# Kernel tuning notes

Hardware: AMD Instinct MI355X
Metric: run time of the kernel (lower is better)

## Reference

```python
import jax, jax.numpy as jnp
from jax import lax

D_MODEL = 1024
BATCH = 32
SEQ = 256
DEPTH = 2
DEC_BATCH = 8
DEC_SEQ = 1024
PAST_LEN = 256

GRID_W = 64
CONV_DIM = 512
CONV_K = 3
NA_HEADS = 8
NA_HD = 64
NA_WIN_R = 8
NA_WIN_C = 16
MLA_HEADS = 8
MLA_NOPE = 64
MLA_ROPE = 32
MLA_V = 64
Q_LORA = 256
KV_LORA = 128
FFN_DIM = 2816
N_BRANCH = 3
N_MOD = 9
ROPE_BASE = 10000.0
EPS = 1e-6
Q_BLOCK = 128
NEG_INF = -1e30
MLA_SCALE = (MLA_NOPE + MLA_ROPE) ** -0.5
NA_SCALE = NA_HD ** -0.5
IN_SPLITS = (CONV_DIM, CONV_DIM, CONV_DIM,
             NA_HEADS * NA_HD, NA_HEADS * NA_HD, NA_HEADS * NA_HD,
             Q_LORA, KV_LORA, MLA_ROPE,
             D_MODEL, D_MODEL, D_MODEL)
IN_DIM = 3 * CONV_DIM + 3 * NA_HEADS * NA_HD + Q_LORA + KV_LORA + MLA_ROPE + N_BRANCH * D_MODEL


def rmsnorm(x, g):
    xf = x.astype(jnp.float32)
    y = xf * lax.rsqrt(jnp.mean(xf * xf, axis=-1, keepdims=True) + EPS)
    return (y * g.astype(jnp.float32)).astype(x.dtype)


def modulate(h, shift, scale):
    return h * (1 + scale) + shift


def swiglu(h, w_gate, w_up, w_down):
    return (jax.nn.silu(h @ w_gate) * (h @ w_up)) @ w_down


def split_cols(u, sizes):
    out, off = [], 0
    for n in sizes:
        out.append(u[..., off:off + n])
        off += n
    return out


def to_heads(t, n_heads):
    b, s, _ = t.shape
    return t.reshape(b, s, n_heads, -1).transpose(0, 2, 1, 3)


def from_heads(t):
    b, h, s, d = t.shape
    return t.transpose(0, 2, 1, 3).reshape(b, s, h * d)


def short_conv(u, w, bias):
    s = u.shape[1]
    pad = CONV_K // 2
    up = jnp.pad(u, ((0, 0), (pad, pad), (0, 0)))
    y = bias
    for i in range(CONV_K):
        y = y + up[:, i:i + s] * w[i]
    return y


def axial_rope(x, rows, cols):
    half = MLA_ROPE // 2
    nf = half // 2
    inv = 1.0 / (ROPE_BASE ** (jnp.arange(nf, dtype=jnp.float32) / nf))

    def rot(xh, pos):
        ang = pos.astype(jnp.float32)[:, None] * inv[None, :]
        cos = jnp.cos(ang).astype(x.dtype)
        sin = jnp.sin(ang).astype(x.dtype)
        x1, x2 = xh[..., :nf], xh[..., nf:]
        return jnp.concatenate([x1 * cos - x2 * sin, x1 * sin + x2 * cos], axis=-1)

    return jnp.concatenate([rot(x[..., :half], rows), rot(x[..., half:], cols)], axis=-1)


def attend_blocked(q, k, v, scale):
    b, h, sq, d = q.shape
    nb = sq // Q_BLOCK
    qb = q.reshape(b, h, nb, Q_BLOCK, d).transpose(2, 0, 1, 3, 4)

    def one(qi):
        s = jnp.einsum('bhqd,bhkd->bhqk', qi, k).astype(jnp.float32) * scale
        p = jax.nn.softmax(s, axis=-1).astype(v.dtype)
        return jnp.einsum('bhqk,bhkd->bhqd', p, v)

    o = lax.map(one, qb)
    return o.transpose(1, 2, 0, 3, 4).reshape(b, h, sq, v.shape[-1])


def neighbourhood_attention(q, k, v, k_ctx, v_ctx, rpb):
    b, h, s, hd = q.shape
    rows = s // GRID_W
    kr = min(NA_WIN_R, rows)
    r = jnp.arange(rows)
    col = jnp.arange(GRID_W)
    row_idx = jnp.clip(r - kr // 2, 0, rows - kr)[:, None] + jnp.arange(kr)[None, :]
    col_start = jnp.clip(col - NA_WIN_C // 2, 0, GRID_W - NA_WIN_C)
    col_rel = col[None, :] - col_start[:, None]
    col_in = (col_rel >= 0) & (col_rel < NA_WIN_C)
    dr = row_idx - r[:, None] + (NA_WIN_R - 1)
    dc = jnp.clip(col[None, :] - col[:, None] + (NA_WIN_C - 1), 0, 2 * NA_WIN_C - 2)
    bias = rpb[:, dr[:, None, :, None], dc[None, :, None, :]].astype(jnp.float32)
    qg = q.reshape(b, h, rows, GRID_W, hd)
    kg = k.reshape(b, h, rows, GRID_W, hd)[:, :, row_idx]
    vg = v.reshape(b, h, rows, GRID_W, hd)[:, :, row_idx]
    s_loc = jnp.einsum('bhrqd,bhrikd->bhrqik', qg, kg).astype(jnp.float32) * NA_SCALE + bias[None]
    s_loc = jnp.where(col_in[:, None, :], s_loc, NEG_INF)
    s_loc = s_loc.reshape(b, h, rows, GRID_W, kr * GRID_W)
    s_ctx = jnp.einsum('bhrqd,bhpd->bhrqp', qg, k_ctx).astype(jnp.float32) * NA_SCALE
    prob = jax.nn.softmax(jnp.concatenate([s_loc, s_ctx], axis=-1), axis=-1).astype(v.dtype)
    p_loc = prob[..., :kr * GRID_W].reshape(b, h, rows, GRID_W, kr, GRID_W)
    p_ctx = prob[..., kr * GRID_W:]
    o = (jnp.einsum('bhrqik,bhrikd->bhrqd', p_loc, vg)
         + jnp.einsum('bhrqp,bhpd->bhrqd', p_ctx, v_ctx))
    return o.reshape(b, h, s, hd)


def mla_expand(c_kv, k_r, w_ukv):
    kv = to_heads(c_kv @ w_ukv, MLA_HEADS)
    k_nope, v = kv[..., :MLA_NOPE], kv[..., MLA_NOPE:]
    b, h, s, _ = k_nope.shape
    k_rope = jnp.broadcast_to(k_r[:, None], (b, h, s, MLA_ROPE))
    return jnp.concatenate([k_nope, k_rope], axis=-1), v


def layer(x, mod, p, ctx=None):
    s = x.shape[1]
    m = lambda i: mod[:, :, i]
    ng = p['norm_g']
    h = modulate(rmsnorm(x, ng[0]), m(0), m(1))
    x = x + 0.5 * m(2) * swiglu(h, p['w_ffn1_gate'], p['w_ffn1_up'], p['w_ffn1_down'])
    h = modulate(rmsnorm(x, ng[1]), m(3), m(4))
    (b_g, c_g, x_c, q_na, k_na, v_na, c_q, c_kv, k_r,
     g_conv, g_na, g_mla) = split_cols(h @ p['w_in'], IN_SPLITS)
    y_conv = b_g * short_conv(c_g * x_c, p['conv_w'], p['conv_b'])
    q_na, k_na, v_na = to_heads(q_na, NA_HEADS), to_heads(k_na, NA_HEADS), to_heads(v_na, NA_HEADS)
    q_m = to_heads(rmsnorm(c_q, p['mla_qnorm']) @ p['w_uq'], MLA_HEADS)
    c_kv = rmsnorm(c_kv, p['mla_kvnorm'])
    if ctx is None:
        o_na = attend_blocked(q_na, k_na, v_na, NA_SCALE)
        k_m, v_m = mla_expand(c_kv, k_r, p['w_ukv'])
        o_m = attend_blocked(q_m, k_m, v_m, MLA_SCALE)
        new = (k_na, v_na, c_kv, k_r)
    else:
        ck_na, cv_na, cc_kv, ck_r = ctx
        o_na = neighbourhood_attention(q_na, k_na, v_na, ck_na, cv_na, p['na_rpb'])
        t = jnp.arange(s)
        rows, cols = t // GRID_W, t % GRID_W
        q_m = jnp.concatenate([q_m[..., :MLA_NOPE], axial_rope(q_m[..., MLA_NOPE:], rows, cols)], axis=-1)
        k_lat, v_lat = mla_expand(c_kv, axial_rope(k_r, rows, cols), p['w_ukv'])
        k_ctx, v_ctx = mla_expand(cc_kv, ck_r, p['w_ukv'])
        o_m = attend_blocked(q_m, jnp.concatenate([k_ctx, k_lat], axis=2),
                             jnp.concatenate([v_ctx, v_lat], axis=2), MLA_SCALE)
        new = None
    z = (jax.nn.sigmoid(g_conv) * (y_conv @ p['w_conv_out'])
         + jax.nn.sigmoid(g_na) * (from_heads(o_na) @ p['w_na_out'])
         + jax.nn.sigmoid(g_mla) * (from_heads(o_m) @ p['w_mla_out']))
    x = x + m(5) * (z @ p['w_o'])
    h = modulate(rmsnorm(x, ng[2]), m(6), m(7))
    x = x + 0.5 * m(8) * swiglu(h, p['w_ffn2_gate'], p['w_ffn2_up'], p['w_ffn2_down'])
    return x, new


def setup_inputs(seed: int = 0) -> dict:
    key = jax.random.key(seed)
    ks = jax.random.split(key, 32)
    f32 = jnp.float32

    def nrm(k, shape, scale):
        return jax.random.normal(k, shape, f32) * scale

    D, L, F = D_MODEL, DEPTH, FFN_DIM
    return {
        'x_prompt': nrm(ks[0], (BATCH, SEQ, D), 1.0),
        'x_sample': nrm(ks[1], (DEC_BATCH, DEC_SEQ, D), 1.0),
        'cache_na_k': nrm(ks[2], (DEC_BATCH, L, NA_HEADS, PAST_LEN, NA_HD), 1.0),
        'cache_na_v': nrm(ks[3], (DEC_BATCH, L, NA_HEADS, PAST_LEN, NA_HD), 1.0),
        'cache_mla_ckv': nrm(ks[4], (DEC_BATCH, L, PAST_LEN, KV_LORA), 1.0),
        'cache_mla_krope': nrm(ks[5], (DEC_BATCH, L, PAST_LEN, MLA_ROPE), 1.0),
        'c': nrm(ks[6], (DEC_BATCH, D), 1.0),
        'c_ctx': nrm(ks[7], (D,), 1.0),
        'w_ada': nrm(ks[8], (L, D, N_MOD * D), 0.3 * D ** -0.5),
        'b_ada': nrm(ks[9], (L, N_MOD * D), 0.01),
        'norm_g': 1.0 + nrm(ks[10], (L, 3, D), 0.02),
        'w_ffn1_gate': nrm(ks[11], (L, D, F), D ** -0.5),
        'w_ffn1_up': nrm(ks[12], (L, D, F), D ** -0.5),
        'w_ffn1_down': nrm(ks[13], (L, F, D), F ** -0.5),
        'w_ffn2_gate': nrm(ks[14], (L, D, F), D ** -0.5),
        'w_ffn2_up': nrm(ks[15], (L, D, F), D ** -0.5),
        'w_ffn2_down': nrm(ks[16], (L, F, D), F ** -0.5),
        'w_in': nrm(ks[17], (L, D, IN_DIM), D ** -0.5),
        'conv_w': nrm(ks[18], (L, CONV_K, CONV_DIM), CONV_K ** -0.5),
        'conv_b': nrm(ks[19], (L, CONV_DIM), 0.01),
        'na_rpb': nrm(ks[20], (L, NA_HEADS, 2 * NA_WIN_R - 1, 2 * NA_WIN_C - 1), 0.1),
        'mla_qnorm': 1.0 + nrm(ks[21], (L, Q_LORA), 0.02),
        'w_uq': nrm(ks[22], (L, Q_LORA, MLA_HEADS * (MLA_NOPE + MLA_ROPE)), Q_LORA ** -0.5),
        'mla_kvnorm': 1.0 + nrm(ks[23], (L, KV_LORA), 0.02),
        'w_ukv': nrm(ks[24], (L, KV_LORA, MLA_HEADS * (MLA_NOPE + MLA_V)), KV_LORA ** -0.5),
        'w_conv_out': nrm(ks[25], (L, CONV_DIM, D), CONV_DIM ** -0.5),
        'w_na_out': nrm(ks[26], (L, NA_HEADS * NA_HD, D), (NA_HEADS * NA_HD) ** -0.5),
        'w_mla_out': nrm(ks[27], (L, MLA_HEADS * MLA_V, D), (MLA_HEADS * MLA_V) ** -0.5),
        'w_o': nrm(ks[28], (L, D, D), D ** -0.5),
        'final_g': 1.0 + nrm(ks[29], (D,), 0.02),
    }


def reference(x_prompt, x_sample, cache_na_k, cache_na_v, cache_mla_ckv, cache_mla_krope, c, c_ctx,
              w_ada, b_ada, norm_g, w_ffn1_gate, w_ffn1_up, w_ffn1_down, w_ffn2_gate, w_ffn2_up, w_ffn2_down,
              w_in, conv_w, conv_b, na_rpb, mla_qnorm, w_uq, mla_kvnorm, w_ukv,
              w_conv_out, w_na_out, w_mla_out, w_o, final_g):
    xp, xs = x_prompt, x_sample
    new_k, new_v, new_ckv, new_kr = [], [], [], []
    for l in range(DEPTH):
        p = dict(norm_g=norm_g[l], w_ffn1_gate=w_ffn1_gate[l], w_ffn1_up=w_ffn1_up[l], w_ffn1_down=w_ffn1_down[l],
                 w_ffn2_gate=w_ffn2_gate[l], w_ffn2_up=w_ffn2_up[l], w_ffn2_down=w_ffn2_down[l],
                 w_in=w_in[l], conv_w=conv_w[l], conv_b=conv_b[l], na_rpb=na_rpb[l],
                 mla_qnorm=mla_qnorm[l], w_uq=w_uq[l], mla_kvnorm=mla_kvnorm[l], w_ukv=w_ukv[l],
                 w_conv_out=w_conv_out[l], w_na_out=w_na_out[l], w_mla_out=w_mla_out[l], w_o=w_o[l])
        mod_ctx = (jax.nn.silu(c_ctx) @ w_ada[l] + b_ada[l]).reshape(1, 1, N_MOD, D_MODEL)
        mod_lat = (jax.nn.silu(c) @ w_ada[l] + b_ada[l]).reshape(-1, 1, N_MOD, D_MODEL)
        xp, (k_na, v_na, ckv, kr) = layer(xp, mod_ctx, p)
        xs, _ = layer(xs, mod_lat, p, (cache_na_k[:, l], cache_na_v[:, l], cache_mla_ckv[:, l], cache_mla_krope[:, l]))
        new_k.append(k_na)
        new_v.append(v_na)
        new_ckv.append(ckv)
        new_kr.append(kr)
    y_prompt = rmsnorm(xp, final_g)
    y_sample = rmsnorm(xs, final_g)
    return (y_prompt, y_sample, jnp.stack(new_k, axis=1), jnp.stack(new_v, axis=1),
            jnp.stack(new_ckv, axis=1), jnp.stack(new_kr, axis=1))
```

## Files before the change

kernel.hip:

```cpp
#include <hip/hip_runtime.h>
#include <hip/hip_cooperative_groups.h>
#include <cstdio>
#include <cstdint>
namespace cg = cooperative_groups;

#define LAS __attribute__((address_space(3)))
typedef unsigned short bf16_t;
typedef short bf16x8 __attribute__((ext_vector_type(8)));
typedef short s16x4 __attribute__((ext_vector_type(4)));
typedef float f32x4 __attribute__((ext_vector_type(4)));
typedef float f32x2 __attribute__((ext_vector_type(2)));
typedef unsigned u32x4 __attribute__((ext_vector_type(4)));
typedef unsigned u32x2 __attribute__((ext_vector_type(2)));

constexpr int D = 1024, FF = 2816, M = 16384, MP = 8192, NL = 2;
constexpr int UN = 6656;
constexpr int UC_BG = 0, UC_CG = 512, UC_XC = 1024, UC_QNA = 1536, UC_KNA = 2048, UC_VNA = 2560, UC_CQ = 3072, UC_CKV = 3328, UC_KR = 3456, UC_G = 3584;
constexpr int UC_QM = 0;
constexpr int UC_ONA = UC_QNA;
constexpr int UC_OM = UC_XC;
constexpr int UC_YC = UC_CQ;
constexpr int UC_Z = UC_KNA;
constexpr float EPS = 1e-6f;
constexpr float LOG2E = 1.4426950408889634f;
// ... 418 lines not shown
                        const u32x4 ga = gA[mm][bj], gb = gB[mm][bj];
#pragma unroll
                        for (int q = 0; q < 4; ++q) {
                            f[2 * q] = (1.f + en(bf_lo(gb[q]))) * __builtin_amdgcn_rcpf(1.f + en(bf_lo(ga[q])));
                            f[2 * q + 1] = (1.f + en(bf_hi(gb[q]))) * __builtin_amdgcn_rcpf(1.f + en(bf_hi(ga[q])));
                        }
                    } else {
                        const u32x4 ga = gA[mm][bj];
#pragma unroll
                        for (int q = 0; q < 4; ++q) { f[2 * q] = __builtin_amdgcn_rcpf(1.f + en(bf_lo(ga[q]))); f[2 * q + 1] = __builtin_amdgcn_rcpf(1.f + en(bf_hi(ga[q]))); }
                    }
#pragma unroll
                    for (int n = 0; n < 2; ++n)
#pragma unroll
                        for (int j = 0; j < 4; ++j) acc[ai][bj][m][n][j] *= f[n * 4 + j];
                    if (seg == 2) {
                        const f32x4 v0 = acc[ai][bj][m][0], v1 = acc[ai][bj][m][1];
                        u32x4 w; w.x = cvt_pk_bf16(v0[0], v0[1]); w.y = cvt_pk_bf16(v0[2], v0[3]); w.z = cvt_pk_bf16(v1[0], v1[1]); w.w = cvt_pk_bf16(v1[2], v1[3]);
                        *(u32x4*)(ur + UC_Z + col) = w;
                    }
                }
            }
          }
    }
};

struct AttnSeg { unsigned k1, k2, v; int ldk1, ldk2, ldv, nkeys; };

template <int DQK, bool NAL>
__device__ __forceinline__ void attn_unit(LAS unsigned char* lds, const int tid, const unsigned char* wsb, const bf16_t* Q, int ldq, bf16_t* O, int ldo, const AttnSeg s0, const AttnSeg s1,
                                          float sc_log2, int qrow0, int rb0, const float* rpb_h) {
    constexpr int KSTR = (DQK + 8) * 2, VSTR = 144, CPR = DQK / 8, NKS = DQK / 32, NQ = 2;
    const int w = __builtin_amdgcn_readfirstlane(tid >> 6), lane = tid & 63, fr = lane & 15, fq = lane >> 4;
    LAS float* biasL = (LAS float*)(lds + 49152);
    __syncthreads();
    if (NAL) { for (int i = tid; i < 15 * 31; i += 512) biasL[i] = rpb_h[i] * LOG2E; }
    bf16x8 qf[NQ][NKS];
#pragma unroll
    for (int qi = 0; qi < NQ; ++qi) { const bf16_t* qr = Q + (size_t)(32 * w + 16 * qi + fr) * ldq + fq * 8;
#pragma unroll
      for (int ks = 0; ks < NKS; ++ks) qf[qi][ks] = *(const bf16x8*)(qr + ks * 32); }
    f32x4 ot[NQ][4];
    float mrun[NQ], lsum[NQ];
#pragma unroll
    for (int qi = 0; qi < NQ; ++qi) { unsigned ni_ = 0xff800000u, z_ = 0u; asm volatile("" : "+v"(ni_), "+v"(z_));
        mrun[qi] = __builtin_bit_cast(float, ni_); lsum[qi] = __builtin_bit_cast(float, z_);
#pragma unroll
        for (int c = 0; c < 4; ++c) ot[qi][c] = (f32x4){0.f, 0.f, 0.f, 0.f}; }
    const int T0 = s0.nkeys >> 6, T = T0 + (s1.nkeys >> 6);
    const int kr0 = tid / CPR, kc0 = tid % CPR;
    const int kr1 = (tid + 512) / CPR, kc1 = (tid + 512) % CPR;
    const bool has2 = (DQK == 96) && (tid < 256);
    const int vr = tid >> 3, vc = tid & 7;
    u32x4 rk0[4], rk1[4], rv[4];
#pragma unroll
    for (int s_ = 0; s_ < 4; ++s_) rk1[s_] = (u32x4){0u, 0u, 0u, 0u};
    const unsigned pa0 = (kc0 < 8) ? s0.k1 + (unsigned)(kr0 * s0.ldk1 + kc0 * 8) * 2u : s0.k2 + (unsigned)(kr0 * s0.ldk2 + (kc0 - 8) * 8) * 2u;
    const unsigned pb0 = (kc0 < 8) ? s1.k1 + (unsigned)(kr0 * s1.ldk1 + kc0 * 8) * 2u : s1.k2 + (unsigned)(kr0 * s1.ldk2 + (kc0 - 8) * 8) * 2u;
    const unsigned sa0 = (unsigned)((kc0 < 8) ? s0.ldk1 : s0.ldk2) * 128u, sb0 = (unsigned)((kc0 < 8) ? s1.ldk1 : s1.ldk2) * 128u;
    const unsigned pa1 = (kc1 < 8) ? s0.k1 + (unsigned)(kr1 * s0.ldk1 + kc1 * 8) * 2u : s0.k2 + (unsigned)(kr1 * s0.ldk2 + (kc1 - 8) * 8) * 2u;
    const unsigned pb1 = (kc1 < 8) ? s1.k1 + (unsigned)(kr1 * s1.ldk1 + kc1 * 8) * 2u : s1.k2 + (unsigned)(kr1 * s1.ldk2 + (kc1 - 8) * 8) * 2u;
    const unsigned sa1 = (unsigned)((kc1 < 8) ? s0.ldk1 : s0.ldk2) * 128u, sb1 = (unsigned)((kc1 < 8) ? s1.ldk1 : s1.ldk2) * 128u;
    const unsigned pav = s0.v + (unsigned)(vr * s0.ldv + vc * 8) * 2u, pbv = s1.v + (unsigned)(vr * s1.ldv + vc * 8) * 2u;
    const unsigned sav = (unsigned)s0.ldv * 128u, sbv = (unsigned)s1.ldv * 128u;
#define ATT_LOAD(ti, S_) do { const bool f_ = (ti) < T0; const unsigned t_ = (unsigned)(f_ ? (ti) : (ti) - T0); \
        rk0[S_] = *(const u32x4*)(wsb + (size_t)((f_ ? pa0 : pb0) + t_ * (f_ ? sa0 : sb0))); \
        if (has2) rk1[S_] = *(const u32x4*)(wsb + (size_t)((f_ ? pa1 : pb1) + t_ * (f_ ? sa1 : sb1))); \
        rv[S_] = *(const u32x4*)(wsb + (size_t)((f_ ? pav : pbv) + t_ * (f_ ? sav : sbv))); } while (0)
#pragma unroll
    for (int s_ = 0; s_ < 4; ++s_) { if (s_ < T) ATT_LOAD(s_, s_); }
    const int qrow = qrow0 + (w >> 1);
    const int qc0 = ((32 * w) & 63) + fr;
    const int bstart = min(max(qrow - 4, 0), 8);
    int dcv[NQ][16]; unsigned vmask[NQ];
#pragma unroll
    for (int qi = 0; qi < NQ; ++qi) {
        vmask[qi] = 0u;
        if (NAL) {
            const int qcol = qc0 + 16 * qi, cs = min(max(qcol - 8, 0), 48);
#pragma unroll
            for (int i = 0; i < 16; ++i) {
                const int kcol = 16 * (i >> 2) + 4 * fq + (i & 3), rel = kcol - cs;
                dcv[qi][i] = min(max(kcol - qcol + 15, 0), 30);
                vmask[qi] |= (rel >= 0 && rel < 16) ? (1u << i) : 0u;
            }
        } else {
#pragma unroll
            for (int i = 0; i < 16; ++i) dcv[qi][i] = 0;
        }
    }
#define ATT_BAR() do { asm volatile("s_waitcnt lgkmcnt(0)" ::: "memory"); __builtin_amdgcn_s_barrier(); asm volatile("" ::: "memory"); } while (0)
    {
        *(LAS u32x4*)(lds + kr0 * KSTR + kc0 * 16) = rk0[0];
        if (has2) *(LAS u32x4*)(lds + kr1 * KSTR + kc1 * 16) = rk1[0];
        *(LAS u32x4*)(lds + 13312 + vr * VSTR + vc * 16) = rv[0];
        if (4 < T) ATT_LOAD(4, 0);
        ATT_BAR();
    }
    for (int tb = 0; tb < T; tb += 4) {
#pragma unroll
      for (int s_ = 0; s_ < 4; ++s_) {
        const int ti = tb + s_;
        if (ti >= T) break;
        LAS unsigned char* Kt = lds + (s_ & 1) * 24576;
        LAS unsigned char* Vt = Kt + 13312;
        if (ti + 1 < T) {
            LAS unsigned char* Kn = lds + ((s_ + 1) & 1) * 24576;
            *(LAS u32x4*)(Kn + kr0 * KSTR + kc0 * 16) = rk0[(s_ + 1) & 3];
            if (has2) *(LAS u32x4*)(Kn + kr1 * KSTR + kc1 * 16) = rk1[(s_ + 1) & 3];
            *(LAS u32x4*)(Kn + 13312 + vr * VSTR + vc * 16) = rv[(s_ + 1) & 3];
            if (ti + 5 < T) ATT_LOAD(ti + 5, (s_ + 1) & 3);
        }
        const bool local = NAL && (ti >= T0);
        const int krow = rb0 + (ti - T0);
        if (!(local && (krow < bstart || krow >= bstart + 8))) {
        f32x4 st[NQ][4];
#pragma unroll
        for (int kb = 0; kb < 4; ++kb) {
#pragma unroll
            for (int qi = 0; qi < NQ; ++qi) st[qi][kb] = (f32x4){0.f, 0.f, 0.f, 0.f};
#pragma unroll
            for (int ks = 0; ks < NKS; ++ks) {
                const bf16x8 kf = *(const LAS bf16x8*)(Kt + (16 * kb + fr) * KSTR + (32 * ks + 8 * fq) * 2);
#pragma unroll
                for (int qi = 0; qi < NQ; ++qi) st[qi][kb] = __builtin_amdgcn_mfma_f32_16x16x32_bf16(kf, qf[qi][ks], st[qi][kb], 0, 0, 0);
            }
        }
        bf16x8 pa[NQ][2];
#pragma unroll
        for (int qi = 0; qi < NQ; ++qi) {
            float mx = -INFINITY;
            if (local) {
                const LAS float* brow = biasL + (krow - qrow + 7) * 31;
#pragma unroll
                for (int kb = 0; kb < 4; ++kb)
#pragma unroll
                    for (int j = 0; j < 4; ++j) {
                        const float bb = brow[dcv[qi][kb * 4 + j]];
                        const float t = ((vmask[qi] >> (kb * 4 + j)) & 1u) ? st[qi][kb][j] * sc_log2 + bb : -1e30f;
                        st[qi][kb][j] = t; mx = fmaxf(mx, t);
                    }
            } else {
#pragma unroll
                for (int kb = 0; kb < 4; ++kb)
#pragma unroll
// ... 3 lines not shown
            const float mold = mrun[qi], mnew = fmaxf(mold, mx);
            mrun[qi] = mnew;
            float ps = 0.f;
#pragma unroll
            for (int kb = 0; kb < 4; ++kb)
#pragma unroll
                for (int j = 0; j < 4; ++j) { const float p = __builtin_amdgcn_exp2f(st[qi][kb][j] - mnew); st[qi][kb][j] = p; ps += p; }
            if (__builtin_amdgcn_ballot_w64(mnew > mold) != 0ull) {
                const float alpha = __builtin_amdgcn_exp2f(mold - mnew);
                lsum[qi] *= alpha;
#pragma unroll
                for (int c = 0; c < 4; ++c) ot[qi][c] = ot[qi][c] * alpha;
            }
            lsum[qi] += ps;
#pragma unroll
            for (int ks2 = 0; ks2 < 2; ++ks2) {
                u32x4 pw; pw.x = cvt_pk_bf16(st[qi][2 * ks2][0], st[qi][2 * ks2][1]); pw.y = cvt_pk_bf16(st[qi][2 * ks2][2], st[qi][2 * ks2][3]);
                pw.z = cvt_pk_bf16(st[qi][2 * ks2 + 1][0], st[qi][2 * ks2 + 1][1]); pw.w = cvt_pk_bf16(st[qi][2 * ks2 + 1][2], st[qi][2 * ks2 + 1][3]);
                pa[qi][ks2] = __builtin_bit_cast(bf16x8, pw);
            }
        }
#pragma unroll
        for (int ks2 = 0; ks2 < 2; ++ks2)
#pragma unroll
            for (int c = 0; c < 4; ++c) {
                LAS unsigned char* vb = Vt + (32 * ks2 + 4 * fq + (fr >> 2)) * VSTR + (16 * c + 4 * (fr & 3)) * 2;
                const s16x4 v0 = __builtin_amdgcn_ds_read_tr16_b64_v4i16((LAS s16x4*)vb);
                const s16x4 v1 = __builtin_amdgcn_ds_read_tr16_b64_v4i16((LAS s16x4*)(vb + 16 * VSTR));
                bf16x8 vf; vf[0] = v0[0]; vf[1] = v0[1]; vf[2] = v0[2]; vf[3] = v0[3]; vf[4] = v1[0]; vf[5] = v1[1]; vf[6] = v1[2]; vf[7] = v1[3];
#pragma unroll
                for (int qi = 0; qi < NQ; ++qi) ot[qi][c] = __builtin_amdgcn_mfma_f32_16x16x32_bf16(vf, pa[qi][ks2], ot[qi][c], 0, 0, 0);
            }
        }
        ATT_BAR();
      }
    }
#undef ATT_BAR
#undef ATT_LOAD
#pragma unroll
    for (int qi = 0; qi < NQ; ++qi) {
        float l = lsum[qi];
        l += shfl_x(l, 16, lane); l += shfl_x(l, 32, lane);
        const float inv = 1.f / l;
        bf16_t* orow = O + (size_t)(32 * w + 16 * qi + fr) * ldo + 4 * fq;
#pragma unroll
        for (int c = 0; c < 4; ++c) { u32x2 wv; wv.x = cvt_pk_bf16(ot[qi][c][0] * inv, ot[qi][c][1] * inv); wv.y = cvt_pk_bf16(ot[qi][c][2] * inv, ot[qi][c][3] * inv); *(u32x2*)(orow + 16 * c) = wv; }
    }
}

#define XB_TMO      128
#define XB_XCNT(j)  (256  + 64 * (j))
#define XB_XSUB(j)  (1280 + 64 * (j))
#define XB_XGEN(j)  (2304 + 64 * (j))
#define XB_TOP      3328
#define XB_TOPGEN   3392
#define XCD_BAR_WORDS 3456
#define XB_SPIN_CAP (1u << 22)
__device__ __forceinline__ unsigned xb_ld(unsigned* p)              { return __hip_atomic_load(p, __ATOMIC_RELAXED, __HIP_MEMORY_SCOPE_AGENT); }
__device__ __forceinline__ unsigned xb_add(unsigned* p, unsigned v) { return __hip_atomic_fetch_add(p, v, __ATOMIC_RELAXED, __HIP_MEMORY_SCOPE_AGENT); }
__device__ __forceinline__ unsigned xb_xcc_id() { return (unsigned)__builtin_amdgcn_s_getreg((3 << 11) | 20) & 0xFu; }
#define XB_SPIN(cond, bar) do { unsigned _sp = 0; while (cond) { __builtin_amdgcn_s_sleep(1); \
    if ((++_sp & 255u) == 0u) { if (xb_ld(&(bar)[XB_TMO])) break; if (_sp > XB_SPIN_CAP) { atomicAdd(&(bar)[XB_TMO], 1u); break; } } } } while (0)
struct XcdBarrier { unsigned* bar; unsigned x; volatile LAS unsigned* st; };
__device__ __forceinline__ void xcd_barrier_complete(unsigned* bar, unsigned x, unsigned& nloc, unsigned& nx) {
    const unsigned G = gridDim.x;
    unsigned sum, cnt, mine, sp = 0u;
    for (;;) {
// ... 49 lines not shown
    f32x4 v[16];
#pragma unroll
    for (int i = 0; i < 16; ++i) v[i] = okc ? *(const f32x4*)(W + (size_t)(k0 + 4 * i + lr) * N + n0 + lc) : (f32x4){0.f, 0.f, 0.f, 0.f};
#pragma unroll
    for (int i = 0; i < 16; ++i) { LAS float* d = scr + (4 * i + lr) * 65 + lc; d[0] = v[i][0]; d[1] = v[i][1]; d[2] = v[i][2]; d[3] = v[i][3]; }
    asm volatile("s_waitcnt lgkmcnt(0)" ::: "memory");
    if (shp) {
        float shv[9], pacc[9];
#pragma unroll
        for (int mb = 0; mb < 9; ++mb) { shv[mb] = shp[(size_t)mb * 9216 + k0 + lane]; pacc[mb] = 0.f; }
#pragma unroll 8
        for (int kk = 0; kk < 64; ++kk) {
            const float w = scr[kk * 65 + lane];
#pragma unroll
            for (int mb = 0; mb < 9; ++mb) pacc[mb] += __builtin_bit_cast(float, __builtin_amdgcn_readlane(__builtin_bit_cast(int, shv[mb]), kk)) * w;
        }
        const int ng = n0 + lane; int r = ng;
        if (map == 1) r = (ng >> 7) * 256 + (ng & 127); else if (map == 2) r = (ng >> 7) * 256 + 128 + (ng & 127); else if (map == 3) r = ng >= 3488 ? ng + 96 : ng;
        if (ng < N) {
#pragma unroll
            for (int mb = 0; mb < 9; ++mb) unsafeAtomicAdd(swp + (size_t)mb * 6656 + r, pacc[mb]);
        }
    }
    const int c = lane & 7;
#pragma unroll
    for (int j = 0; j < 8; ++j) { const int n = (lane >> 3) + 8 * j; const LAS float* sp = scr + (8 * c) * 65 + n;
        u32x4 o; o.x = cvt_pk_bf16(sp[0 * 65], sp[1 * 65]); o.y = cvt_pk_bf16(sp[2 * 65], sp[3 * 65]); o.z = cvt_pk_bf16(sp[4 * 65], sp[5 * 65]); o.w = cvt_pk_bf16(sp[6 * 65], sp[7 * 65]);
        const int ng = n0 + n; int r = ng;
        if (map == 1) r = (ng >> 7) * 256 + (ng & 127); else if (map == 2) r = (ng >> 7) * 256 + 128 + (ng & 127); else if (map == 3) r = ng >= 3488 ? ng + 96 : ng;
        if (ng < N) *(u32x4*)(WT + (size_t)r * K + k0 + 8 * c) = o; }
    asm volatile("s_waitcnt lgkmcnt(0)" ::: "memory");
}

__global__ void __launch_bounds__(512, 2) fwd_kernel(Params p) {
    extern __shared__ __attribute__((aligned(16))) unsigned char lds_raw[];
    LAS unsigned char* lds = (LAS unsigned char*)lds_raw;
    cg::grid_group grid = cg::this_grid();
    const int G = gridDim.x;
    unsigned char* ws = p.ws;
    float* MOD = (float*)(ws + WS_MOD);
    f32x2* ROPE = (f32x2*)(ws + WS_ROPE);
    bf16_t* WB = (bf16_t*)(ws + WS_W);
    bf16_t* H = (bf16_t*)(ws + WS_H);
    bf16_t* YC = (bf16_t*)(ws + WS_H + HO_YC);
    bf16_t* CQN = (bf16_t*)(ws + WS_H + HO_CQN);
    bf16_t* CKVN = (bf16_t*)(ws + WS_H + HO_CKVN);
    bf16_t* KR = (bf16_t*)(ws + WS_H + HO_KR);
    bf16_t* U = (bf16_t*)(ws + WS_U);
    bf16_t* ACT = U;
    bf16_t* KVX = (bf16_t*)(ws + WS_KVX);
    bf16_t* CK = (bf16_t*)(ws + WS_CK);
    bf16_t* CV = (bf16_t*)(ws + WS_CV);
    float* X = p.out;
    float* SS = (float*)(ws + WS_SS);
    float* SW = (float*)(ws + WS_SW);

    LAS unsigned* stw = (LAS unsigned*)(lds + 139264);
    if (threadIdx.x < 4) stw[threadIdx.x] = 0u;
    __syncthreads();
    unsigned* barw = (unsigned*)(ws + WS_BAR);
    int ph = p.ph_lo;
    const int wave_s = __builtin_amdgcn_readfirstlane(threadIdx.x >> 6);
    const unsigned long long* tab = (const unsigned long long*)(ws + WS_TAB);
    XcdBarrier xb; xb.bar = barw; xb.x = xb_xcc_id(); xb.st = (volatile LAS unsigned*)stw;
    if (threadIdx.x == 0) (void)xb_add(&barw[XB_XCNT(xb.x)], 1u);
    if (ph == 0) {
// ... 74 lines not shown
                f32x4* xr = (f32x4*)(X + (size_t)r * D) + lane;
                const float rstd = rsqrtf(ss[r] * (1.f / D) + EPS);
#pragma unroll
                for (int j = 0; j < 4; ++j) { const f32x4 gv = *((const f32x4*)g + lane + 64 * j); xr[64 * j] = xr[64 * j] * rstd * gv; }
            }
        } else {
            const int l = (ph - 1) / 13, k = (ph - 1) % 13;
            const float* modl = MOD + (size_t)l * 9 * 9216;
            float* SWl = SW + (size_t)l * 27 * 6656;
            if (k == 0) {
                PHASE_IDS();
                if (l == 0) {
                    const float* g = ldptr(tab, 10);
                    for (int r = gw; r < M; r += NGW) {
                        const float* src = r < MP ? ldptr(tab, 0) + (size_t)r * D : ldptr(tab, 1) + (size_t)(r - MP) * D;
                        const f32x4* xr = (const f32x4*)src + lane;
                        const float* mv = modl + (size_t)mod_index(r) * 9216 + 1024;
                        f32x4 v[4]; float s = 0.f;
#pragma unroll
                        for (int j = 0; j < 4; ++j) { v[j] = xr[64 * j]; s += (v[j].x * v[j].x + v[j].y * v[j].y) + (v[j].z * v[j].z + v[j].w * v[j].w); }
                        s = wave_sum(s, lane);
                        if (lane == 0) SS[r] = s;
                        f32x4* xo = (f32x4*)(X + (size_t)r * D) + lane;
                        u32x2* ho = (u32x2*)(H + (size_t)r * D) + lane;
#pragma unroll
                        for (int j = 0; j < 4; ++j) {
                            xo[64 * j] = v[j];
                            const f32x4 gv = *((const f32x4*)g + lane + 64 * j), sc = *((const f32x4*)mv + lane + 64 * j);
                            const f32x4 h = v[j] * gv * (sc + 1.f);
                            u32x2 o; o.x = cvt_pk_bf16(h[0], h[1]); o.y = cvt_pk_bf16(h[2], h[3]); ho[64 * j] = o;
                        }
                    }
                }
                {
                    LAS float* scr = (LAS float*)(lds + wave * 16640);
                    constexpr int I_F = 16 * 44, I_IN = 16 * 103, I_UQ = 4 * 12, I_UKV = 2 * 16, I_B = 8 * 16, I_O = 16 * 16;
                    constexpr int NIT = 6 * I_F + I_IN + I_UQ + I_UKV + 3 * I_B + I_O;
                    for (int it = gw; it < NIT; it += NGW) {
                        int r = it;
                        if (r < I_F) { transpose_item(ldptr(tab, 11) + (size_t)l * D * FF, D, FF, WB + WO_GU1, 1, scr, r, lane, modl + 0 * 3072, SWl + (size_t)0 * 9 * 6656); continue; } r -= I_F;
                        if (r < I_F) { transpose_item(ldptr(tab, 12) + (size_t)l * D * FF, D, FF, WB + WO_GU1, 2, scr, r, lane, modl + 0 * 3072, SWl + (size_t)0 * 9 * 6656); continue; } r -= I_F;
                        if (r < I_F) { transpose_item(ldptr(tab, 13) + (size_t)l * D * FF, FF, D, WB + WO_D1, 0, scr, r, lane); continue; } r -= I_F;
                        if (r < I_F) { transpose_item(ldptr(tab, 14) + (size_t)l * D * FF, D, FF, WB + WO_GU2, 1, scr, r, lane, modl + 2 * 3072, SWl + (size_t)2 * 9 * 6656); continue; } r -= I_F;
                        if (r < I_F) { transpose_item(ldptr(tab, 15) + (size_t)l * D * FF, D, FF, WB + WO_GU2, 2, scr, r, lane, modl + 2 * 3072, SWl + (size_t)2 * 9 * 6656); continue; } r -= I_F;
                        if (r < I_F) { transpose_item(ldptr(tab, 16) + (size_t)l * D * FF, FF, D, WB + WO_D2, 0, scr, r, lane); continue; } r -= I_F;
                        if (r < I_IN) { transpose_item(ldptr(tab, 17) + (size_t)l * D * 6560, D, 6560, WB + WO_IN, 3, scr, r, lane, modl + 1 * 3072, SWl + (size_t)1 * 9 * 6656); continue; } r -= I_IN;
                        if (r < I_UQ) { transpose_item(ldptr(tab, 22) + (size_t)l * 256 * 768, 256, 768, WB + WO_UQ, 0, scr, r, lane); continue; } r -= I_UQ;
                        if (r < I_UKV) { transpose_item(ldptr(tab, 24) + (size_t)l * 128 * 1024, 128, 1024, WB + WO_UKV, 0, scr, r, lane); continue; } r -= I_UKV;
                        if (r < I_B) { transpose_item(ldptr(tab, 25) + (size_t)l * 512 * D, 512, D, WB + WO_C, 0, scr, r, lane); continue; } r -= I_B;
                        if (r < I_B) { transpose_item(ldptr(tab, 26) + (size_t)l * 512 * D, 512, D, WB + WO_N, 0, scr, r, lane); continue; } r -= I_B;
                        if (r < I_B) { transpose_item(ldptr(tab, 27) + (size_t)l * 512 * D, 512, D, WB + WO_M, 0, scr, r, lane); continue; } r -= I_B;
                        transpose_item(ldptr(tab, 28) + (size_t)l * D * D, D, D, WB + WO_O, 0, scr, r, lane);
                    }
                }
            } else if (k == 1) {
            } else if (k == 2 || k == 11) {
                PHASE_IDS();
                pg8::Gemm g{H, WB + (k == 2 ? WO_GU1 : WO_GU2), D, D, D};
                pg8::StaticOrder S; S.init(M, 5632, G, bid);
                EpiSwiglu E{ACT, SS + (size_t)(3 * l + (k == 2 ? 0 : 2)) * M, SWl + (size_t)(k == 2 ? 0 : 2) * 9 * 6656};
                pg8::gemm_phase<EpiSwiglu>(lds, tid, g, S, E);
            } else if (k == 3 || k == 12 || k == 10) {
                PHASE_IDS();
                pg8::Gemm g;
                if (k == 10) g = pg8::Gemm{U + UC_Z, WB + WO_O, UN, D, D};
                else g = pg8::Gemm{ACT, WB + (k == 3 ? WO_D1 : WO_D2), FF, FF, FF};
                pg8::StaticOrder S; S.init(M, D, G, bid);
                const int w = k == 3 ? 1 : (k == 10 ? 2 : 3);
                const int ln = w == 3 ? l + 1 : l, wn = w == 3 ? 0 : w;
                const bool hasn = ln < NL;
                if (!hasn && G == 256) {
                    EpiResidT<true> E{X, ws, 0.5f, l * 9 * 9216 + 8 * 1024, 3 * l + w, -2, 0};
                    pg8::gemm_phase<EpiResidT<true>>(lds, tid, g, S, E);
                } else {
                    EpiResidT<false> E{X, ws, k == 10 ? 1.0f : 0.5f, l * 9 * 9216 + (k == 3 ? 2 : (k == 10 ? 5 : 8)) * 1024, 3 * l + w,
                               hasn ? (ln * 3 + wn) * D : -1, (hasn ? ln : 0) * 9 * 9216 + (3 * wn + 1) * 1024};
                    pg8::gemm_phase<EpiResidT<false>>(lds, tid, g, S, E);
                }
            } else if (k == 4) {
                PHASE_IDS();
                pg8::Gemm g{H, WB + WO_IN, D, D, D};
                pg8::StaticOrder S; S.init(M, UN, G, bid);
                EpiIn E{U, p.out, l, SS + (size_t)(3 * l + 1) * M, SWl + (size_t)1 * 9 * 6656};
                pg8::gemm_phase<EpiIn>(lds, tid, g, S, E);
            } else if (k == 5) {
                PHASE_IDS();
                const float* cw = ldptr(tab, 18) + (size_t)l * 3 * 512; const float* cbias = ldptr(tab, 19) + (size_t)l * 512;
                const float* qn = ldptr(tab, 21) + (size_t)l * 256; const float* kvn = ldptr(tab, 23) + (size_t)l * 128;
#define PREP_LOAD(R_, X) \
                    const int r##X = (R_); const bf16_t* ur##X = U + (size_t)r##X * UN; \
                    const bool smp##X = r##X >= MP; const int s##X = smp##X ? ((r##X - MP) & 1023) : (r##X & 255); \
                    const bool hasp##X = s##X != 0, hasn##X = smp##X ? (s##X != 1023) : (s##X != 255); \
                    const int c##X = 8 * lane; \
                    const u32x4 bg##X = *(const u32x4*)(ur##X + UC_BG + c##X), cg0##X = *(const u32x4*)(ur##X + UC_CG + c##X), xc0##X = *(const u32x4*)(ur##X + UC_XC + c##X); \
                    u32x4 cgp##X = (u32x4){0u, 0u, 0u, 0u}, xcp##X = cgp##X, cgn##X = cgp##X, xcn##X = cgp##X; \
                    if (hasp##X) { cgp##X = *(const u32x4*)(ur##X - UN + UC_CG + c##X); xcp##X = *(const u32x4*)(ur##X - UN + UC_XC + c##X); } \
                    if (hasn##X) { cgn##X = *(const u32x4*)(ur##X + UN + UC_CG + c##X); xcn##X = *(const u32x4*)(ur##X + UN + UC_XC + c##X); } \
                    const u32x2 vq##X = *(const u32x2*)(ur##X + UC_CQ + 4 * lane); \
                    const unsigned vk##X = *(const unsigned*)(ur##X + UC_CKV + 2 * lane); \
                    const bf16_t vr##X = ur##X[UC_KR + (lane & 31)];
#define PREP_DONE(X) { \
                    u32x4 ycw; \
                    {   float o[8]; \
                        _Pragma("unroll") for (int q = 0; q < 4; ++q) { \
                            _Pragma("unroll") for (int hh = 0; hh < 2; ++hh) { \
                                const int ch = c##X + 2 * q + hh; \
                                const float pb = hh ? bf_hi(bg##X[q]) : bf_lo(bg##X[q]); \
                                const float pc = (hh ? bf_hi(cg0##X[q]) : bf_lo(cg0##X[q])) * (hh ? bf_hi(xc0##X[q]) : bf_lo(xc0##X[q])); \
                                const float pp = (hh ? bf_hi(cgp##X[q]) : bf_lo(cgp##X[q])) * (hh ? bf_hi(xcp##X[q]) : bf_lo(xcp##X[q])); \
                                const float pn = (hh ? bf_hi(cgn##X[q]) : bf_lo(cgn##X[q])) * (hh ? bf_hi(xcn##X[q]) : bf_lo(xcn##X[q])); \
// ... 6 lines not shown
                        const float rstd = 1.f / sqrtf(wave_sum(a0 * a0 + a1 * a1 + a2 * a2 + a3 * a3, lane) * (1.f / 256.f) + EPS); \
                        const f32x4 gq = *(const f32x4*)(qn + 4 * lane); \
                        u32x2 o; o.x = cvt_pk_bf16(a0 * rstd * gq[0], a1 * rstd * gq[1]); o.y = cvt_pk_bf16(a2 * rstd * gq[2], a3 * rstd * gq[3]); \
                        *(u32x2*)(CQN + (size_t)r##X * 256 + 4 * lane) = o; \
                    } \
                    {   const float a0 = bf_lo(vk##X), a1 = bf_hi(vk##X); \
                        const float rstd = 1.f / sqrtf(wave_sum(a0 * a0 + a1 * a1, lane) * (1.f / 128.f) + EPS); \
                        const f32x2 gk = *(const f32x2*)(kvn + 2 * lane); \
                        const float o0 = a0 * rstd * gk.x, o1 = a1 * rstd * gk.y; \
                        *(unsigned*)(CKVN + (size_t)r##X * 128 + 2 * lane) = cvt_pk_bf16(o0, o1); \
                        if (!smp##X) *(f32x2*)(p.out + OUT_CKV + ((size_t)((r##X >> 8) * 2 + l) * 256 + (r##X & 255)) * 128 + 2 * lane) = (f32x2){o0, o1}; \
                    } \
                    {   const int e = lane & 31; \
                        float v = bf1(vr##X); \
                        const float pr = shfl_x(v, 8, lane); \
                        if (smp##X) { \
                            const int pos = (e >= 16) ? (s##X & 63) : (s##X >> 6); \
                            const f32x2 cs = ROPE[pos * 8 + (e & 7)]; \
                            v = (e & 8) ? (pr * cs.y + v * cs.x) : (v * cs.x - pr * cs.y); \
                        } \
                        if (lane < 32) KR[(size_t)r##X * 32 + e] = f2bf(v); \
                    } \
                    *(u32x4*)((bf16_t*)ur##X + UC_YC + 8 * lane) = ycw;     \
                }
                for (int r = gw; r < M; r += 2 * NGW) {
                    const int r2 = r + NGW; const bool two = r2 < M;
                    PREP_LOAD(r, A)
                    PREP_LOAD(two ? r2 : r, B)
                    PREP_DONE(A)
                    if (two) PREP_DONE(B)
                }
#undef PREP_LOAD
#undef PREP_DONE
                for (int r = M + gw; r < M + 2048; r += NGW) {
                    const int idx = r - M, b = idx >> 8, pp = idx & 255;
                    const f32x2 v = *(const f32x2*)(ldptr(tab, 4) + ((size_t)(b * 2 + l) * 256 + pp) * 128 + 2 * lane);
                    *(unsigned*)(CKVN + (size_t)r * 128 + 2 * lane) = cvt_pk_bf16(v.x, v.y);
                    if (lane < 32) KR[(size_t)r * 32 + lane] = f2bf(ldptr(tab, 5)[((size_t)(b * 2 + l) * 256 + pp) * 32 + lane]);
                }
            } else if (k == 6) {
                PHASE_IDS();
                int kq = 256; asm volatile("" : "+s"(kq));
                pg8::Gemm g{CQN, WB + WO_UQ, kq, kq, kq};
                pg8::StaticOrder S; S.init(M, 768, G, bid);
                EpiQ E{U, ROPE};
                pg8::gemm_phase<EpiQ>(lds, tid, g, S, E);
            } else if (k == 7) {
                PHASE_IDS();
                pg8::Gemm g{CKVN, WB + WO_UKV, 128, 128, 128};
                pg8::StaticOrder S; S.init(M + 2048, 1024, G, (bid + 192) % G);
                EpiPlain E{KVX, 1024};
                pg8::gemm_phase<EpiPlain>(lds, tid, g, S, E);
            } else if (k == 8) {
                PHASE_IDS();
                const float sc_na = 0.125f * LOG2E, sc_mla = 0.10206207261596575f * LOG2E;
                const int ona_col = UC_ONA;
                for (int u = bid; u < 1024; u += G) {
                    const int type = u >> 8, v = u & 255;
                    if (type == 0) {
                        const int bh = (v & 7) + 8 * (v >> 5), b = bh >> 3, h = bh & 7, qb = (v >> 3) & 3;
                        const size_t r0 = MP + (size_t)b * 1024, rq = r0 + qb * 256, rc = M + (size_t)b * 256;
                        AttnSeg s0{(unsigned)(WS_KVX + (rc * 1024 + h * 128) * 2), (unsigned)(WS_H + HO_KR + rc * 32 * 2), (unsigned)(WS_KVX + (rc * 1024 + h * 128 + 64) * 2), 1024, 32, 1024, 256};
                        AttnSeg s1{(unsigned)(WS_KVX + (r0 * 1024 + h * 128) * 2), (unsigned)(WS_H + HO_KR + r0 * 32 * 2), (unsigned)(WS_KVX + (r0 * 1024 + h * 128 + 64) * 2), 1024, 32, 1024, 1024};
                        attn_unit<96, false>(lds, tid, ws, U + rq * UN + UC_QM + h * 96, UN, U + rq * UN + UC_OM + h * 64, UN, s0, s1, sc_mla, 0, 0, nullptr);
                    } else if (type == 1) {
                        const int bh = (v & 7) + 8 * (v >> 5), b = bh >> 3, h = bh & 7, qb = (v >> 3) & 3;
                        const size_t r0 = MP + (size_t)b * 1024, rq = r0 + qb * 256;
                        const int qrow0 = 4 * qb, rb0 = min(max(qrow0 - 4, 0), 8), rb1 = min(max(qrow0 + 3 - 4, 0), 8) + 8;
                        const size_t co = ((size_t)((b * 2 + l) * 8 + h) * 256) * 64;
                        AttnSeg s0{(unsigned)(WS_CK + co * 2), (unsigned)(WS_CK + co * 2), (unsigned)(WS_CV + co * 2), 64, 64, 64, 256};
                        const size_t rl = r0 + (size_t)rb0 * 64;
                        AttnSeg s1{(unsigned)(WS_U + (rl * UN + UC_KNA + h * 64) * 2), (unsigned)(WS_U + (rl * UN + UC_KNA + h * 64) * 2), (unsigned)(WS_U + (rl * UN + UC_VNA + h * 64) * 2), UN, UN, UN, (rb1 - rb0) * 64};
                        attn_unit<64, true>(lds, tid, ws, U + rq * UN + UC_QNA + h * 64, UN, U + rq * UN + ona_col + h * 64, UN, s0, s1, sc_na, qrow0, rb0,
                                            ldptr(tab, 20) + (size_t)(l * 8 + h) * 465);
                    } else if (type == 2) {
                        const int b = v >> 3, h = v & 7;
                        const size_t r0 = (size_t)b * 256;
                        AttnSeg s0{(unsigned)(WS_U + (r0 * UN + UC_KNA + h * 64) * 2), (unsigned)(WS_U + (r0 * UN + UC_KNA + h * 64) * 2), (unsigned)(WS_U + (r0 * UN + UC_VNA + h * 64) * 2), UN, UN, UN, 256};
                        AttnSeg s1 = s0; s1.nkeys = 0;
                        attn_unit<64, false>(lds, tid, ws, U + r0 * UN + UC_QNA + h * 64, UN, U + r0 * UN + ona_col + h * 64, UN, s0, s1, sc_na, 0, 0, nullptr);
                    } else {
                        const int b = v >> 3, h = v & 7;
                        const size_t r0 = (size_t)b * 256;
                        AttnSeg s0{(unsigned)(WS_KVX + (r0 * 1024 + h * 128) * 2), (unsigned)(WS_H + HO_KR + r0 * 32 * 2), (unsigned)(WS_KVX + (r0 * 1024 + h * 128 + 64) * 2), 1024, 32, 1024, 256};
                        AttnSeg s1 = s0; s1.nkeys = 0;
                        attn_unit<96, false>(lds, tid, ws, U + r0 * UN + UC_QM + h * 96, UN, U + r0 * UN + UC_OM + h * 64, UN, s0, s1, sc_mla, 0, 0, nullptr);
                    }
                }
            } else if (k == 9) {
                PHASE_IDS();
                pg8::Gemm g{U, WB + WO_C, UN, 512, 512};
                pg8::StaticOrder S; S.init(M, D, G, bid, 3);
                EpiZ3 E{U};
                pg8::gemm_phase<EpiZ3, true>(lds, tid, g, S, E);
            }
        }
        if (ph + 1 < p.ph_hi && !(ph != 27 && ((ph - 1) % 13) == 6) && !(ph != 27 && ((ph - 1) % 13) == 1) && !(ph == 26 && G == 256)) xcd_barrier(xb, wave_s);
        if (PROBE_MASK != 0) { if (ph != 27 && ((PROBE_MASK >> ((ph - 1) % 13)) & 1) && !did) { did = 1; if (((ph - 1) % 13) == 6) xcd_barrier(xb, wave_s); --ph; } else did = 0; }
        for (int sr = 0; sr < PROBE_SYNC; ++sr) xcd_barrier(xb, wave_s);
    }
}

extern "C" void kernel_launch(void* const* d_in, const int* in_sizes, int n_in, void* d_out, int out_size, void* d_ws, size_t ws_size, hipStream_t stream) {
    static int grid = 0;
    if (grid == 0) {
        if (n_in != 30 || ws_size < WS_END) { fprintf(stderr, "kernel_launch: unexpected n_in %d / ws_size %zu\n", n_in, ws_size); grid = -1; return; }
        int dev = 0, cus = 0, per_cu = 0;
        hipGetDevice(&dev);
        hipDeviceGetAttribute(&cus, hipDeviceAttributeMultiprocessorCount, dev);
        hipFuncSetAttribute((const void*)fwd_kernel, hipFuncAttributeMaxDynamicSharedMemorySize, LDS_BYTES);
        hipOccupancyMaxActiveBlocksPerMultiprocessor(&per_cu, (const void*)fwd_kernel, 512, LDS_BYTES);
        if (per_cu < 1) { fprintf(stderr, "kernel_launch: occupancy query says %d blocks/CU\n", per_cu); per_cu = 1; }
        if (per_cu > 1) per_cu = 1;
        grid = cus * per_cu;
        (void)hipGetLastError();
    }
    if (grid < 0) return;
    if (hipMemsetAsync((char*)d_ws + WS_BAR, 0, XCD_BAR_WORDS * 4, stream) != hipSuccess) { fprintf(stderr, "memset(bar) failed\n"); return; }
    Params p{};
    for (int i = 0; i < 30; ++i) p.in[i] = (const float*)d_in[i];
    p.out = (float*)d_out; p.ws = (unsigned char*)d_ws; p.ph_lo = 0; p.ph_hi = 28;
    void* args[] = {&p};
    hipError_t e = hipLaunchCooperativeKernel((const void*)fwd_kernel, dim3(grid), dim3(512), args, LDS_BYTES, stream);
    if (e != hipSuccess) fprintf(stderr, "cooperative launch failed: %s (grid %d)\n", hipGetErrorString(e), grid);
}
```

Baseline: 2.368 ms.

## Overlap next-layer weight conversion with current phases; single-buffer attention LDS

Splits the per-layer weight transpose/convert work so that layer l+1's weights are converted at the tail of the last residual GEMM phase of layer l. Only the W_ffn2_down slice is deferred to a later prep phase, and one grid-wide barrier is dropped so that conversion overlaps other work instead of running as a serial step. The attention unit also goes from double-buffered K/V tiles in LDS to a single buffer with two barriers per tile, which shrinks its LDS footprint (the bias table moves to offset 32768) but serialises the LDS store and compute of each tile. The K dimension of the UKV GEMM is also hidden from the compiler as an opaque scalar.

Result: no change. 2.331 ms (median of 2 runs) (-1.6%).

```diff
diff --git a/kernel.hip b/kernel.hip
--- a/kernel.hip
+++ b/kernel.hip
@@ -474,7 +474,9 @@
                                           float sc_log2, int qrow0, int rb0, const float* rpb_h) {
     constexpr int KSTR = (DQK + 8) * 2, VSTR = 144, CPR = DQK / 8, NKS = DQK / 32, NQ = 2;
     const int w = __builtin_amdgcn_readfirstlane(tid >> 6), lane = tid & 63, fr = lane & 15, fq = lane >> 4;
-    LAS float* biasL = (LAS float*)(lds + 49152);
+    LAS unsigned char* Kt = lds;
+    LAS unsigned char* Vt = lds + 16384;
+    LAS float* biasL = (LAS float*)(lds + 32768);
     __syncthreads();
     if (NAL) { for (int i = tid; i < 15 * 31; i += 512) biasL[i] = rpb_h[i] * LOG2E; }
     bf16x8 qf[NQ][NKS];
@@ -532,27 +534,17 @@
         }
     }
 #define ATT_BAR() do { asm volatile("s_waitcnt lgkmcnt(0)" ::: "memory"); __builtin_amdgcn_s_barrier(); asm volatile("" ::: "memory"); } while (0)
-    {
-        *(LAS u32x4*)(lds + kr0 * KSTR + kc0 * 16) = rk0[0];
-        if (has2) *(LAS u32x4*)(lds + kr1 * KSTR + kc1 * 16) = rk1[0];
-        *(LAS u32x4*)(lds + 13312 + vr * VSTR + vc * 16) = rv[0];
-        if (4 < T) ATT_LOAD(4, 0);
-        ATT_BAR();
-    }
     for (int tb = 0; tb < T; tb += 4) {
 #pragma unroll
       for (int s_ = 0; s_ < 4; ++s_) {
         const int ti = tb + s_;
         if (ti >= T) break;
-        LAS unsigned char* Kt = lds + (s_ & 1) * 24576;
-        LAS unsigned char* Vt = Kt + 13312;
-        if (ti + 1 < T) {
-            LAS unsigned char* Kn = lds + ((s_ + 1) & 1) * 24576;
-            *(LAS u32x4*)(Kn + kr0 * KSTR + kc0 * 16) = rk0[(s_ + 1) & 3];
-            if (has2) *(LAS u32x4*)(Kn + kr1 * KSTR + kc1 * 16) = rk1[(s_ + 1) & 3];
-            *(LAS u32x4*)(Kn + 13312 + vr * VSTR + vc * 16) = rv[(s_ + 1) & 3];
-            if (ti + 5 < T) ATT_LOAD(ti + 5, (s_ + 1) & 3);
-        }
+        ATT_BAR();
+        *(LAS u32x4*)(Kt + kr0 * KSTR + kc0 * 16) = rk0[s_];
+        if (has2) *(LAS u32x4*)(Kt + kr1 * KSTR + kc1 * 16) = rk1[s_];
+        *(LAS u32x4*)(Vt + vr * VSTR + vc * 16) = rv[s_];
+        ATT_BAR();
+        if (ti + 4 < T) ATT_LOAD(ti + 4, s_);
         const bool local = NAL && (ti >= T0);
         const int krow = rb0 + (ti - T0);
         if (!(local && (krow < bstart || krow >= bstart + 8))) {
@@ -622,7 +614,6 @@
                 for (int qi = 0; qi < NQ; ++qi) ot[qi][c] = __builtin_amdgcn_mfma_f32_16x16x32_bf16(vf, pa[qi][ks2], ot[qi][c], 0, 0, 0);
             }
         }
-        ATT_BAR();
       }
     }
 #undef ATT_BAR
@@ -738,6 +729,30 @@
     asm volatile("s_waitcnt lgkmcnt(0)" ::: "memory");
 }
 
+constexpr int CV_IF = 16 * 44, CV_NIT = 6 * (16 * 44) + 16 * 103 + 4 * 12 + 2 * 16 + 3 * (8 * 16) + 16 * 16;
+#define CONVERT_RANGE(LL, IT0, ITEND) \
+                { \
+                    LAS float* scr = (LAS float*)(lds + wave * 16640); const float* MODL_ = MOD + (size_t)(LL) * 9 * 9216; float* SWL_ = SW + (size_t)(LL) * 27 * 6656; \
+                    constexpr int I_F = 16 * 44, I_IN = 16 * 103, I_UQ = 4 * 12, I_UKV = 2 * 16, I_B = 8 * 16, I_O = 16 * 16; \
+                    constexpr int NIT = 6 * I_F + I_IN + I_UQ + I_UKV + 3 * I_B + I_O; \
+                    for (int it = (IT0); it < (ITEND); it += NGW) { \
+                        int r = it; \
+                        if (r < I_F) { transpose_item(ldptr(tab, 11) + (size_t)(LL) * D * FF, D, FF, WB + WO_GU1, 1, scr, r, lane, MODL_ + 0 * 3072, SWL_ + (size_t)0 * 9 * 6656); continue; } r -= I_F; \
+                        if (r < I_F) { transpose_item(ldptr(tab, 12) + (size_t)(LL) * D * FF, D, FF, WB + WO_GU1, 2, scr, r, lane, MODL_ + 0 * 3072, SWL_ + (size_t)0 * 9 * 6656); continue; } r -= I_F; \
+                        if (r < I_F) { transpose_item(ldptr(tab, 13) + (size_t)(LL) * D * FF, FF, D, WB + WO_D1, 0, scr, r, lane); continue; } r -= I_F; \
+                        if (r < I_F) { transpose_item(ldptr(tab, 14) + (size_t)(LL) * D * FF, D, FF, WB + WO_GU2, 1, scr, r, lane, MODL_ + 2 * 3072, SWL_ + (size_t)2 * 9 * 6656); continue; } r -= I_F; \
+                        if (r < I_F) { transpose_item(ldptr(tab, 15) + (size_t)(LL) * D * FF, D, FF, WB + WO_GU2, 2, scr, r, lane, MODL_ + 2 * 3072, SWL_ + (size_t)2 * 9 * 6656); continue; } r -= I_F; \
+                        if (r < I_IN) { transpose_item(ldptr(tab, 17) + (size_t)(LL) * D * 6560, D, 6560, WB + WO_IN, 3, scr, r, lane, MODL_ + 1 * 3072, SWL_ + (size_t)1 * 9 * 6656); continue; } r -= I_IN; \
+                        if (r < I_UQ) { transpose_item(ldptr(tab, 22) + (size_t)(LL) * 256 * 768, 256, 768, WB + WO_UQ, 0, scr, r, lane); continue; } r -= I_UQ; \
+                        if (r < I_UKV) { transpose_item(ldptr(tab, 24) + (size_t)(LL) * 128 * 1024, 128, 1024, WB + WO_UKV, 0, scr, r, lane); continue; } r -= I_UKV; \
+                        if (r < I_B) { transpose_item(ldptr(tab, 25) + (size_t)(LL) * 512 * D, 512, D, WB + WO_C, 0, scr, r, lane); continue; } r -= I_B; \
+                        if (r < I_B) { transpose_item(ldptr(tab, 26) + (size_t)(LL) * 512 * D, 512, D, WB + WO_N, 0, scr, r, lane); continue; } r -= I_B; \
+                        if (r < I_B) { transpose_item(ldptr(tab, 27) + (size_t)(LL) * 512 * D, 512, D, WB + WO_M, 0, scr, r, lane); continue; } r -= I_B; \
+                        if (r < I_O) { transpose_item(ldptr(tab, 28) + (size_t)(LL) * D * D, D, D, WB + WO_O, 0, scr, r, lane); continue; } r -= I_O; \
+                        transpose_item(ldptr(tab, 16) + (size_t)(LL) * D * FF, FF, D, WB + WO_D2, 0, scr, r, lane);     \
+                    } \
+                }
+
 __global__ void __launch_bounds__(512, 2) fwd_kernel(Params p) {
     extern __shared__ __attribute__((aligned(16))) unsigned char lds_raw[];
     LAS unsigned char* lds = (LAS unsigned char*)lds_raw;
@@ -878,27 +893,7 @@
                         }
                     }
                 }
-                {
-                    LAS float* scr = (LAS float*)(lds + wave * 16640);
-                    constexpr int I_F = 16 * 44, I_IN = 16 * 103, I_UQ = 4 * 12, I_UKV = 2 * 16, I_B = 8 * 16, I_O = 16 * 16;
-                    constexpr int NIT = 6 * I_F + I_IN + I_UQ + I_UKV + 3 * I_B + I_O;
-                    for (int it = gw; it < NIT; it += NGW) {
-                        int r = it;
-                        if (r < I_F) { transpose_item(ldptr(tab, 11) + (size_t)l * D * FF, D, FF, WB + WO_GU1, 1, scr, r, lane, modl + 0 * 3072, SWl + (size_t)0 * 9 * 6656); continue; } r -= I_F;
-                        if (r < I_F) { transpose_item(ldptr(tab, 12) + (size_t)l * D * FF, D, FF, WB + WO_GU1, 2, scr, r, lane, modl + 0 * 3072, SWl + (size_t)0 * 9 * 6656); continue; } r -= I_F;
-                        if (r < I_F) { transpose_item(ldptr(tab, 13) + (size_t)l * D * FF, FF, D, WB + WO_D1, 0, scr, r, lane); continue; } r -= I_F;
-                        if (r < I_F) { transpose_item(ldptr(tab, 14) + (size_t)l * D * FF, D, FF, WB + WO_GU2, 1, scr, r, lane, modl + 2 * 3072, SWl + (size_t)2 * 9 * 6656); continue; } r -= I_F;
-                        if (r < I_F) { transpose_item(ldptr(tab, 15) + (size_t)l * D * FF, D, FF, WB + WO_GU2, 2, scr, r, lane, modl + 2 * 3072, SWl + (size_t)2 * 9 * 6656); continue; } r -= I_F;
-                        if (r < I_F) { transpose_item(ldptr(tab, 16) + (size_t)l * D * FF, FF, D, WB + WO_D2, 0, scr, r, lane); continue; } r -= I_F;
-                        if (r < I_IN) { transpose_item(ldptr(tab, 17) + (size_t)l * D * 6560, D, 6560, WB + WO_IN, 3, scr, r, lane, modl + 1 * 3072, SWl + (size_t)1 * 9 * 6656); continue; } r -= I_IN;
-                        if (r < I_UQ) { transpose_item(ldptr(tab, 22) + (size_t)l * 256 * 768, 256, 768, WB + WO_UQ, 0, scr, r, lane); continue; } r -= I_UQ;
-                        if (r < I_UKV) { transpose_item(ldptr(tab, 24) + (size_t)l * 128 * 1024, 128, 1024, WB + WO_UKV, 0, scr, r, lane); continue; } r -= I_UKV;
-                        if (r < I_B) { transpose_item(ldptr(tab, 25) + (size_t)l * 512 * D, 512, D, WB + WO_C, 0, scr, r, lane); continue; } r -= I_B;
-                        if (r < I_B) { transpose_item(ldptr(tab, 26) + (size_t)l * 512 * D, 512, D, WB + WO_N, 0, scr, r, lane); continue; } r -= I_B;
-                        if (r < I_B) { transpose_item(ldptr(tab, 27) + (size_t)l * 512 * D, 512, D, WB + WO_M, 0, scr, r, lane); continue; } r -= I_B;
-                        transpose_item(ldptr(tab, 28) + (size_t)l * D * D, D, D, WB + WO_O, 0, scr, r, lane);
-                    }
-                }
+                if (l == 0) CONVERT_RANGE(0, gw, CV_NIT)
             } else if (k == 1) {
             } else if (k == 2 || k == 11) {
                 PHASE_IDS();
@@ -922,6 +917,11 @@
                     EpiResidT<false> E{X, ws, k == 10 ? 1.0f : 0.5f, l * 9 * 9216 + (k == 3 ? 2 : (k == 10 ? 5 : 8)) * 1024, 3 * l + w,
                                hasn ? (ln * 3 + wn) * D : -1, (hasn ? ln : 0) * 9 * 9216 + (3 * wn + 1) * 1024};
                     pg8::gemm_phase<EpiResidT<false>>(lds, tid, g, S, E);
+                    if (k == 12 && l + 1 < NL) {
+                        int tid_c = wave_s * 64 + lane_id_v(); asm volatile("" : "+v"(tid_c));
+                        const int lane = tid_c & 63, wave = __builtin_amdgcn_readfirstlane(tid_c >> 6); const int gw = (int)blockIdx.x * 8 + wave, NGW = G * 8;
+                        CONVERT_RANGE(l + 1, gw, CV_NIT - CV_IF)
+                    }
                 }
             } else if (k == 4) {
                 PHASE_IDS();
@@ -994,6 +994,7 @@
                 }
 #undef PREP_LOAD
 #undef PREP_DONE
+                if (l > 0) CONVERT_RANGE(l, CV_NIT - CV_IF + gw, CV_NIT)
                 for (int r = M + gw; r < M + 2048; r += NGW) {
                     const int idx = r - M, b = idx >> 8, pp = idx & 255;
                     const f32x2 v = *(const f32x2*)(ldptr(tab, 4) + ((size_t)(b * 2 + l) * 256 + pp) * 128 + 2 * lane);
@@ -1009,7 +1010,8 @@
                 pg8::gemm_phase<EpiQ>(lds, tid, g, S, E);
             } else if (k == 7) {
                 PHASE_IDS();
-                pg8::Gemm g{CKVN, WB + WO_UKV, 128, 128, 128};
+                int kk_ = 128; asm volatile("" : "+s"(kk_));
+                pg8::Gemm g{CKVN, WB + WO_UKV, kk_, kk_, kk_};
                 pg8::StaticOrder S; S.init(M + 2048, 1024, G, (bid + 192) % G);
                 EpiPlain E{KVX, 1024};
                 pg8::gemm_phase<EpiPlain>(lds, tid, g, S, E);
@@ -1057,7 +1059,7 @@
                 pg8::gemm_phase<EpiZ3, true>(lds, tid, g, S, E);
             }
         }
-        if (ph + 1 < p.ph_hi && !(ph != 27 && ((ph - 1) % 13) == 6) && !(ph != 27 && ((ph - 1) % 13) == 1) && !(ph == 26 && G == 256)) xcd_barrier(xb, wave_s);
+        if (ph + 1 < p.ph_hi && !(ph != 27 && ((ph - 1) % 13) == 6) && !(ph != 27 && ((ph - 1) % 13) == 1) && !(ph == 14) && !(ph == 26 && G == 256)) xcd_barrier(xb, wave_s);
         if (PROBE_MASK != 0) { if (ph != 27 && ((PROBE_MASK >> ((ph - 1) % 13)) & 1) && !did) { did = 1; if (((ph - 1) % 13) == 6) xcd_barrier(xb, wave_s); --ph; } else did = 0; }
         for (int sr = 0; sr < PROBE_SYNC; ++sr) xcd_barrier(xb, wave_s);
     }
```
